# Performance work log

Measured on AMD Instinct MI355X. Metric: run time of the kernel, lower is better.

## Reference

```python
import math
import jax
import jax.numpy as jnp
from jax import lax

D_MODEL = 1024
BATCH = 4
SEQ = 8192
DEPTH = 2

CTX_LEN = 256
GRID_W = 64
N_MOD = 9
EPS = 1e-6
NEG_INF = -1e30
HALF_STEP = 0.5
D_FF = 2816
FOURIER_GROUPS = 4
FOURIER_GW = D_MODEL // 8
D_FOURIER = FOURIER_GROUPS * FOURIER_GW
D_CONV = D_MODEL // 2
CONV_W = 31
EV_IN = D_FOURIER + 2 * D_CONV
EV_OUT = D_FOURIER + D_CONV
HEAD_DIM = 64
ROPE_BASE = 10000.0
H_DIFF = 4
DIFF_QK = H_DIFF * 2 * HEAD_DIM
DIFF_V = H_DIFF * 2 * HEAD_DIM
H_WIN = 8
H_WIN_KV = 2
WIN_G = H_WIN // H_WIN_KV
WIN_Q = H_WIN * HEAD_DIM
WIN_KV = H_WIN_KV * HEAD_DIM
WINDOW = 128
Q_BLOCK = 128
SPAN = Q_BLOCK + 2 * WINDOW
OD_SPLITS = (DIFF_QK, 2 * DIFF_QK, 2 * DIFF_QK + DIFF_V, 2 * DIFF_QK + DIFF_V + WIN_Q, 2 * DIFF_QK + DIFF_V + WIN_Q + WIN_KV)
OD_IN = 2 * DIFF_QK + DIFF_V + WIN_Q + 2 * WIN_KV
OD_OUT = DIFF_V + WIN_Q


def rms_norm(x, g):
    xf = x.astype(jnp.float32)
    y = xf * lax.rsqrt(jnp.mean(xf * xf, axis=-1, keepdims=True) + EPS)
    return (y * g.astype(jnp.float32)).astype(x.dtype)


def layer_norm(x, g, b):
    xf = x.astype(jnp.float32)
    xc = xf - jnp.mean(xf, axis=-1, keepdims=True)
    var = jnp.mean(xc * xc, axis=-1, keepdims=True)
    return (xc * lax.rsqrt(var + EPS) * g.astype(jnp.float32) + b.astype(jnp.float32)).astype(x.dtype)


def swiglu(h, w_in, w_out):
    gate, up = jnp.split(h @ w_in, 2, axis=-1)
    return (jax.nn.silu(gate) * up) @ w_out


def axial_rope_tables(rows):
    t = jnp.arange(rows * GRID_W)
    row = (t // GRID_W).astype(jnp.float32)
    col = (t % GRID_W).astype(jnp.float32)
    axis_dim = HEAD_DIM // 2
    inv_freq = ROPE_BASE ** (-jnp.arange(0, axis_dim, 2, dtype=jnp.float32) / axis_dim)
    ang_r = row[:, None] * inv_freq[None, :]
    ang_c = col[:, None] * inv_freq[None, :]
    return (jnp.cos(ang_r), jnp.sin(ang_r), jnp.cos(ang_c), jnp.sin(ang_c))


def _rotate(x, cos, sin):
    x1, x2 = jnp.split(x, 2, axis=-1)
    return jnp.concatenate([x1 * cos - x2 * sin, x2 * cos + x1 * sin], axis=-1)


def apply_axial_rope(x, rope):
    shp = (x.shape[1],) + (1,) * (x.ndim - 3) + (-1,)
    cr, sr, cc, sc = (t.reshape(shp).astype(x.dtype) for t in rope)
    xr, xc = jnp.split(x, 2, axis=-1)
    return jnp.concatenate([_rotate(xr, cr, sr), _rotate(xc, cc, sc)], axis=-1)


def fourier_conv_mix(h, w_in, conv_w, conv_b, ln_g, ln_b, w_out):
    B, L, _ = h.shape
    a, g = jnp.split(h @ w_in, [D_FOURIER], axis=-1)
    af = a.astype(jnp.float32).reshape(B, L, FOURIER_GROUPS, FOURIER_GW)
    fa = jnp.fft.fft2(af, axes=(1, 3), norm='ortho').real.astype(h.dtype).reshape(B, L, D_FOURIER)
    u = g[..., :D_CONV] * jax.nn.sigmoid(g[..., D_CONV:])
    u = lax.conv_general_dilated(u, conv_w[:, None, :], window_strides=(1,),
                                 padding=[(CONV_W // 2, CONV_W // 2)],
                                 dimension_numbers=('NWC', 'WIO', 'NWC'),
                                 feature_group_count=D_CONV) + conv_b
    u = jax.nn.silu(layer_norm(u, ln_g, ln_b))
    return jnp.concatenate([fa, u], axis=-1) @ w_out


def diff_attend(q1, q2, k1, k2, v, lam):
    scale = HEAD_DIM ** -0.5
    p1 = jax.nn.softmax(jnp.einsum('bhqd,bhkd->bhqk', q1, k1).astype(jnp.float32) * scale, axis=-1)
    p2 = jax.nn.softmax(jnp.einsum('bhqd,bhkd->bhqk', q2, k2).astype(jnp.float32) * scale, axis=-1)
    return jnp.einsum('bhqk,bhkd->bhqd', (p1 - lam * p2).astype(v.dtype), v)


def sink_attend(q, k_ctx, v_ctx, sink, k_win=None, v_win=None, mask=None):
    scale = HEAD_DIM ** -0.5
    B, Q = q.shape[:2]
    n_ctx = k_ctx.shape[1]
    parts = [jnp.broadcast_to(sink.astype(jnp.float32)[None, :, :, None, None], (B, H_WIN_KV, WIN_G, Q, 1)),
             jnp.einsum('bqhgd,bkhd->bhgqk', q, k_ctx).astype(jnp.float32) * scale]
    if k_win is not None:
        s_w = jnp.einsum('bqhgd,bkhd->bhgqk', q, k_win).astype(jnp.float32) * scale
        parts.append(jnp.where(mask, s_w, NEG_INF))
    p = jax.nn.softmax(jnp.concatenate(parts, axis=-1), axis=-1).astype(v_ctx.dtype)
    out = jnp.einsum('bhgqk,bkhd->bqhgd', p[..., 1:1 + n_ctx], v_ctx)
    if k_win is not None:
        out = out + jnp.einsum('bhgqk,bkhd->bqhgd', p[..., 1 + n_ctx:], v_win)
    return out


def diff_window_mix(hx, hc, w_in, lam_vec, subln_g, sink, w_out, lam_init, rope, ctx_out):
    B, S, _ = hx.shape
    C = hc.shape[1]
    nb = S // Q_BLOCK
    lv = lam_vec.astype(jnp.float32)
    lam = jnp.exp(jnp.sum(lv[0] * lv[1])) - jnp.exp(jnp.sum(lv[2] * lv[3])) + lam_init
    sink_g = sink.reshape(H_WIN_KV, WIN_G)

    def project(h):
        L = h.shape[1]
        dq, dk, dv, wq, wk, wv = jnp.split(h @ w_in, OD_SPLITS, axis=-1)
        return (dq.reshape(B, L, H_DIFF, 2, HEAD_DIM), dk.reshape(B, L, H_DIFF, 2, HEAD_DIM),
                dv.reshape(B, L, H_DIFF, 2 * HEAD_DIM), wq.reshape(B, L, H_WIN_KV, WIN_G, HEAD_DIM),
                wk.reshape(B, L, H_WIN_KV, HEAD_DIM), wv.reshape(B, L, H_WIN_KV, HEAD_DIM))

    dqx, dkx, dvx, wqx, wkx, wvx = project(hx)
    dqc, dkc, dvc, wqc, wkc, wvc = project(hc)
    dqx, dkx, wqx, wkx = (apply_axial_rope(t, rope) for t in (dqx, dkx, wqx, wkx))

    dk_all = jnp.concatenate([dkc, dkx], axis=1)
    k1 = dk_all[:, :, :, 0].transpose(0, 2, 1, 3)
    k2 = dk_all[:, :, :, 1].transpose(0, 2, 1, 3)
    v_all = jnp.concatenate([dvc, dvx], axis=1).transpose(0, 2, 1, 3)

    def to_blocks(q):
        return q.reshape(B, nb, Q_BLOCK, H_DIFF, HEAD_DIM).transpose(1, 0, 3, 2, 4)

    o = lax.map(lambda qs: diff_attend(qs[0], qs[1], k1, k2, v_all, lam),
                (to_blocks(dqx[:, :, :, 0]), to_blocks(dqx[:, :, :, 1])))
    o = o.transpose(1, 0, 3, 2, 4).reshape(B, S, H_DIFF, 2 * HEAD_DIM)
    diff_x = (rms_norm(o, subln_g) * (1.0 - lam_init)).reshape(B, S, DIFF_V)

    kp = jnp.pad(wkx, ((0, 0), (WINDOW, WINDOW), (0, 0), (0, 0)))
    vp = jnp.pad(wvx, ((0, 0), (WINDOW, WINDOW), (0, 0), (0, 0)))
    qb = jnp.moveaxis(wqx.reshape(B, nb, Q_BLOCK, H_WIN_KV, WIN_G, HEAD_DIM), 1, 0)
    offs_q = jnp.arange(Q_BLOCK)
    offs_k = jnp.arange(SPAN)

    def win_block(args):
        i, q = args
        start = i * Q_BLOCK
        kw = lax.dynamic_slice_in_dim(kp, start, SPAN, axis=1)
        vw = lax.dynamic_slice_in_dim(vp, start, SPAN, axis=1)
        qpos = start + offs_q
        kpos = start - WINDOW + offs_k
        mask = (jnp.abs(kpos[None, :] - qpos[:, None]) <= WINDOW) & (kpos >= 0)[None, :] & (kpos < S)[None, :]
        return sink_attend(q, wkc, wvc, sink_g, kw, vw, mask)

    wo = lax.map(win_block, (jnp.arange(nb), qb))
    win_x = jnp.moveaxis(wo, 0, 1).reshape(B, S, WIN_Q)
    yx = jnp.concatenate([diff_x, win_x], axis=-1) @ w_out
    if not ctx_out:
        return yx, None

    oc = diff_attend(dqc[:, :, :, 0].transpose(0, 2, 1, 3), dqc[:, :, :, 1].transpose(0, 2, 1, 3),
                     dkc[:, :, :, 0].transpose(0, 2, 1, 3), dkc[:, :, :, 1].transpose(0, 2, 1, 3),
                     dvc.transpose(0, 2, 1, 3), lam)
    diff_c = (rms_norm(oc.transpose(0, 2, 1, 3), subln_g) * (1.0 - lam_init)).reshape(B, C, DIFF_V)
    win_c = sink_attend(wqc, wkc, wvc, sink_g).reshape(B, C, WIN_Q)
    yc = jnp.concatenate([diff_c, win_c], axis=-1) @ w_out
    return yx, yc


def _pre(h, g, m, s):
    return rms_norm(h, g) * (1 + m[3 * s + 1]) + m[3 * s]


def _post(h, y, g, m, s, w):
    return h + w * m[3 * s + 2] * rms_norm(y, g)


def setup_inputs(seed: int = 0) -> dict:
    key = jax.random.key(seed)
    ks = jax.random.split(key, 21)
    n_even = (DEPTH + 1) // 2
    n_odd = DEPTH // 2
    D = D_MODEL

    def nrm(k, shape, scale):
        return jax.random.normal(k, shape, jnp.float32) * scale

    return {
        'x': nrm(ks[0], (BATCH, SEQ, D), 1.0),
        'c': nrm(ks[1], (BATCH, D), 1.0),
        'ctx': nrm(ks[2], (BATCH, CTX_LEN, D), 1.0),
        'c_ctx': nrm(ks[3], (D,), 1.0),
        'w_mod': nrm(ks[4], (DEPTH, D, N_MOD * D), 0.5 * D ** -0.5),
        'b_mod': nrm(ks[5], (DEPTH, N_MOD * D), 0.02),
        'norm_pre': 1.0 + nrm(ks[6], (DEPTH, 3, D), 0.05),
        'norm_post': 1.0 + nrm(ks[7], (DEPTH, 3, D), 0.05),
        'ffn_w_in': nrm(ks[8], (DEPTH, 2, D, 2 * D_FF), D ** -0.5),
        'ffn_w_out': nrm(ks[9], (DEPTH, 2, D_FF, D), D_FF ** -0.5),
        'ev_w_in': nrm(ks[10], (n_even, D, EV_IN), D ** -0.5),
        'ev_conv_w': nrm(ks[11], (n_even, CONV_W, D_CONV), CONV_W ** -0.5),
        'ev_conv_b': nrm(ks[12], (n_even, D_CONV), 0.02),
        'ev_ln_g': 1.0 + nrm(ks[13], (n_even, D_CONV), 0.05),
        'ev_ln_b': nrm(ks[14], (n_even, D_CONV), 0.02),
        'ev_w_out': nrm(ks[15], (n_even, EV_OUT, D), EV_OUT ** -0.5),
        'od_w_in': nrm(ks[16], (n_odd, D, OD_IN), D ** -0.5),
        'od_lambda': nrm(ks[17], (n_odd, 4, HEAD_DIM), 0.1),
        'od_subln_g': 1.0 + nrm(ks[18], (n_odd, 2 * HEAD_DIM), 0.05),
        'od_sink': nrm(ks[19], (n_odd, H_WIN), 0.5),
        'od_w_out': nrm(ks[20], (n_odd, OD_OUT, D), OD_OUT ** -0.5),
    }


def reference(x, c, ctx, c_ctx, w_mod, b_mod, norm_pre, norm_post, ffn_w_in, ffn_w_out,
              ev_w_in, ev_conv_w, ev_conv_b, ev_ln_g, ev_ln_b, ev_w_out,
              od_w_in, od_lambda, od_subln_g, od_sink, od_w_out):
    B, n_tok, D = x.shape
    rows = n_tok // GRID_W
    rope = axial_rope_tables(rows)
    for l in range(DEPTH):
        last = l == DEPTH - 1
        odd = l % 2 == 1
        ctx_in = (not last) or odd
        ctx_out = not last
        mx = (jax.nn.silu(c) @ w_mod[l] + b_mod[l]).reshape(B, N_MOD, D).transpose(1, 0, 2)[:, :, None, :]
        mc = (jax.nn.silu(c_ctx) @ w_mod[l] + b_mod[l]).reshape(N_MOD, 1, 1, D)
        x = _post(x, swiglu(_pre(x, norm_pre[l, 0], mx, 0), ffn_w_in[l, 0], ffn_w_out[l, 0]),
                  norm_post[l, 0], mx, 0, HALF_STEP)
        if ctx_in:
            ctx = _post(ctx, swiglu(_pre(ctx, norm_pre[l, 0], mc, 0), ffn_w_in[l, 0], ffn_w_out[l, 0]),
                        norm_post[l, 0], mc, 0, HALF_STEP)
        hx = _pre(x, norm_pre[l, 1], mx, 1)
        j = l // 2
        if odd:
            hc = _pre(ctx, norm_pre[l, 1], mc, 1)
            lam_init = 0.8 - 0.6 * math.exp(-0.3 * l)
            yx, yc = diff_window_mix(hx, hc, od_w_in[j], od_lambda[j], od_subln_g[j], od_sink[j],
                                     od_w_out[j], lam_init, rope, ctx_out)
        else:
            yx = fourier_conv_mix(hx, ev_w_in[j], ev_conv_w[j], ev_conv_b[j], ev_ln_g[j], ev_ln_b[j], ev_w_out[j])
# ... rest of the reference not shown
```

## Files before the change

kernel.hip:

```cpp
#include <hip/hip_runtime.h>
#include <hip/hip_cooperative_groups.h>
#include <cstdio>
#include <cstdint>
namespace cg = cooperative_groups;
namespace pg8 {
#define PG8_LAS __attribute__((address_space(3)))
typedef unsigned short bf16_t;
typedef short bf16x8 __attribute__((ext_vector_type(8)));
typedef float f32x4 __attribute__((ext_vector_type(4)));
typedef unsigned u32x4 __attribute__((ext_vector_type(4)));
constexpr int BM = 256, BK = 64, HALF = 128, HTB = HALF * BK * 2  , STAGE_BYTES = 8 * HTB, NXCD = 8, WGM = 8;

__host__ __device__ __forceinline__ int lds_byte(int r, int c) { const int st = (r >> 4) * 2 + (c >> 5), rr = r & 15, cc = c & 31, ob = rr * 64 + cc * 2; return st * 1024 + (ob ^ (((ob >> 9) & 1) << 5)); }
__host__ __device__ __forceinline__ void stage_rc(int b, int& R, int& C) { const int st = b / 1024, sb = b % 1024, swz = sb ^ (((sb >> 9) & 1) << 5); R = (st >> 1) * 16 + swz / 64; C = (st & 1) * 32 + (swz % 64) / 2; }
__host__ __device__ __forceinline__ int perm32(int rho) { const int n = rho >> 4, i = rho & 15; return 8 * (i >> 2) + 4 * n + (i & 3); }

struct Unit { int pm, pn, ks; };
struct Gemm { const bf16_t* A; const bf16_t* Bt; int M, N, K, ld; };

struct StaticOrder {
    int nM, nN, nwg, G, c;
    __host__ __device__ void init(int M, int N, int G_, int c_) { nM = M / BM; nN = N / BM; nwg = nM * nN; G = G_; c = c_; }
    __host__ __device__ bool next(int i, Unit& u) const {
        const long L = (long)i * G + c; if (L >= nwg) return false;
// ... 11 lines not shown
typedef unsigned short bf16;
typedef unsigned char uchar;
typedef float f32x2_t __attribute__((ext_vector_type(2)));
typedef __bf16 bf16x2_t __attribute__((ext_vector_type(2)));
typedef float f32x4 __attribute__((ext_vector_type(4)));
typedef float f32x16 __attribute__((ext_vector_type(16)));
typedef unsigned u32x2 __attribute__((ext_vector_type(2)));
typedef unsigned u32x4 __attribute__((ext_vector_type(4)));
typedef short bf16x8 __attribute__((ext_vector_type(8)));
typedef short s16x4 __attribute__((ext_vector_type(4)));
#define MFMA32(a, b, c) __builtin_amdgcn_mfma_f32_32x32x16_bf16((a), (b), (c), 0, 0, 0)

DI unsigned pk2(float lo, float hi) { f32x2_t v = {lo, hi}; bf16x2_t b = __builtin_convertvector(v, bf16x2_t); return __builtin_bit_cast(unsigned, b); }
DI float bflo(unsigned w) { return __uint_as_float(w << 16); }
DI float bfhi(unsigned w) { return __uint_as_float(w & 0xffff0000u); }
DI float wave_sum(float v) {
#pragma unroll
    for (int o = 1; o < 64; o <<= 1) v += __shfl_xor(v, o);
    return v;
}
DI float sigm(float x) { return __builtin_amdgcn_rcpf(1.0f + __builtin_amdgcn_exp2f(-1.4426950408889634f * x)); }
DI float silu(float x) { return x * sigm(x); }

constexpr int DM = 1024, NB = 4, SEQ = 8192, CTX = 256, DFF = 2816;
constexpr int MX = NB * SEQ;
constexpr int MC = NB * CTX;
constexpr int MT = MX + MC;
constexpr int KV = CTX + SEQ;
constexpr float EPS = 1e-6f;
constexpr float LOG2E = 1.4426950408889634f;
constexpr float LAM_INIT = 0.35550906759096926f;

constexpr size_t MiB = 1u << 20;
constexpr size_t WS_MODP = 10 * MiB  , WS_MOD = 4 * MiB, WS_ROPE = 5 * MiB, WS_COST = 5 * MiB + 65536, WS_NSIN = 5 * MiB + 2 * 65536, WS_CTXR = 6 * MiB;
constexpr size_t WS_W1T = 16 * MiB, WS_W2T = 60 * MiB, WS_WEVIN = 82 * MiB, WS_WEVOUT = 86 * MiB, WS_WODIN = 88 * MiB, WS_WODOUT = 93 * MiB, WS_DFTC = 95 * MiB;
constexpr size_t WS_H = 96 * MiB, WS_Y = 162 * MiB, WS_BIG = 228 * MiB;
constexpr size_t WS_ACT = WS_BIG;
constexpr size_t WS_PQ = WS_BIG, WS_UG = 294 * MiB, WS_BDFT = 327 * MiB, WS_BDFTC = 359 * MiB, WS_DFTM = 360 * MiB;
constexpr size_t WS_DS = 424 * MiB;
constexpr size_t WS_QD = WS_BIG, WS_QW = 260 * MiB, WS_DK = 292 * MiB, WS_DVT = 325 * MiB, WS_WK = 358 * MiB, WS_WVT = 367 * MiB;
constexpr size_t WS_XF = 410 * MiB;
constexpr size_t WS_YS = 488 * MiB;
constexpr size_t WS_END = 510 * MiB;
constexpr size_t W1T_SZ = (size_t)2 * DFF * DM, W2T_SZ = (size_t)DM * DFF;

constexpr int LDS_BYTES = 147456;

struct Args { const float* in[21]; float* out; unsigned char* ws; int ph_lo, ph_hi; };
enum { I_X = 0, I_C, I_CTX, I_CCTX, I_WMOD, I_BMOD, I_NPRE, I_NPOST, I_FWIN, I_FWOUT, I_EVWIN, I_EVCW, I_EVCB, I_EVLNG, I_EVLNB, I_EVWOUT, I_ODWIN, I_ODLAM, I_ODSUBG, I_ODSINK, I_ODWOUT };

namespace pg8 {
struct EpiY {
    static constexpr bool PERM = true, AFTER_DRAIN = false;
    GAS bf16_t* O; int ldc; float sc; int dft; int L; int rowbase; int slab;
    __device__ __forceinline__ void operator()(const f32x4 (&acc)[2][2][4][2], const Unit& u, int wr, int wc, int fr, int fq) const {
        const int row0 = u.pm * BM + wr * 64 + fr;
        GAS bf16_t* base; int colt;
        if (dft) { base = O + (size_t)(rowbase + (u.pn >> 1) * L) * ldc + (u.pn & 1) * 256; colt = 0; } else { base = O + (size_t)u.ks * slab; colt = u.pn * BM; }
        const int col0 = colt + wc * 32 + 8 * fq;
#pragma unroll
        for (int ai = 0; ai < 2; ++ai)
#pragma unroll
            for (int m = 0; m < 4; ++m) { GAS bf16_t* rowp = base + (size_t)(row0 + ai * HALF + m * 16) * ldc + col0;
#pragma unroll
                for (int bj = 0; bj < 2; ++bj) { const f32x4 v0 = acc[ai][bj][m][0] * sc, v1 = acc[ai][bj][m][1] * sc;
                    u32x4 w; w.x = pk2(v0[0], v0[1]); w.y = pk2(v0[2], v0[3]); w.z = pk2(v1[0], v1[1]); w.w = pk2(v1[2], v1[3]);
// ... 300 lines not shown
            wt[(size_t)(g * 128 + lane) * 1024 + k] = (bf16)(pk2(p0, 0.f) & 0xffff);
            wt[(size_t)(g * 128 + 64 + lane) * 1024 + k] = (bf16)(pk2(p1, 0.f) & 0xffff);
            wt[(size_t)(512 + g * 128 + lane) * 1024 + k] = (bf16)(pk2(q0, 0.f) & 0xffff);
            wt[(size_t)(512 + g * 128 + 64 + lane) * 1024 + k] = (bf16)(pk2(q1, 0.f) & 0xffff);
            continue;
        }
        it -= N_PQ;
        if (it < N_COS) { const int mm = it * 64 + lane; float s, c; sincospif((float)mm * (1.0f / 4096.0f), &s, &c);
            WSP(bf16, WS_COST)[mm] = (bf16)(pk2(c, 0.f) & 0xffff); WSP(bf16, WS_NSIN)[mm] = (bf16)(pk2(-s, 0.f) & 0xffff); continue; }
        it -= N_COS;
        if (it < N_DFTC) { const int idx = it * 64 + lane, j = idx >> 8, kk = idx & 255; float v;
            if (kk <= 128) v = cospif((float)((j * kk) & 255) * (1.0f / 128.0f)); else v = -sinpif((float)((j * (kk - 128)) & 255) * (1.0f / 128.0f));
            WSP(bf16, WS_DFTC)[idx] = (bf16)(pk2(v, 0.f) & 0xffff); continue; }
        it -= N_DFTC;
        { const int idx = it * 64 + lane, p = idx >> 4, i = idx & 15; const float inv = powf(10000.0f, -(float)i * (1.0f / 16.0f)); const float ang = (float)p * inv;
            f32x2_t cs; cs.x = cosf(ang); cs.y = sinf(ang); WSP(f32x2_t, WS_ROPE)[idx] = cs; }
    }
}

DI void phase_modred(const Ctx& C) {
    const GAS float* mp = WSP(float, WS_MODP); GAS float* mo = WSP(float, WS_MOD);
    for (int idx = C.blk * 512 + C.tid; idx < 2 * 5 * 9216; idx += C.G * 512) {
        const int l = idx / 46080, rem = idx % 46080, mi = rem / 9216, n = rem % 9216;
        float s = INP(I_BMOD)[l * 9216 + n];
#pragma unroll
        for (int kc = 0; kc < 16; ++kc) s += mp[((size_t)(kc * 2 + l) * 5 + mi) * 9216 + n];
        mo[idx] = s;
    }
}

DI void phase_e(const Ctx& C, int nslab, int has_post, int pl, int ps, float pw, int has_pre, int ql, int qs, int nrows,
                const GAS float* xsrc, const GAS float* csrc, GAS float* xdst, GAS float* cdst, bool xs16, bool xd16) {
    const int lane = C.lane;
#define ECOL(j) (512 * ((j) >> 1) + 8 * lane + 4 * ((j) & 1))
    const int xpb = (MX + C.G - 1) / C.G, cpb = nrows > MX ? (MC + C.G - 1) / C.G : 0, total = xpb + cpb;
    const GAS float* mod = WSP(float, WS_MOD); const GAS bf16* Y = WSP(bf16, WS_Y); const GAS bf16* YS = WSP(bf16, WS_YS); GAS bf16* H = WSP(bf16, WS_H);
    f32x4 gpo[4], gpr[4], gt[4], sc[4], sh[4]; int cur = -1;
#pragma unroll
    for (int j = 0; j < 4; ++j) {
        gpo[j] = has_post ? *(const GAS f32x4*)(INP(I_NPOST) + (pl * 3 + ps) * 1024 + ECOL(j)) : (f32x4){0.f, 0.f, 0.f, 0.f};
        gpr[j] = has_pre ? *(const GAS f32x4*)(INP(I_NPRE) + (ql * 3 + qs) * 1024 + ECOL(j)) : (f32x4){0.f, 0.f, 0.f, 0.f};
        gt[j] = sc[j] = sh[j] = (f32x4){0.f, 0.f, 0.f, 0.f};
    }
    f32x4 vN[4], vM[4]; u32x2 yN[4], yM[4];
#define E_ROW(i) ((i) < xpb ? C.blk * xpb + (i) : MX + C.blk * cpb + ((i) - xpb))
#define E_LOAD(i, V, Yw) do { const int row_ = E_ROW(i); const bool isx_ = row_ < MX; \
        if (isx_ && xs16) { const GAS bf16* s16_ = (const GAS bf16*)xsrc + (size_t)row_ * 1024; \
            _Pragma("unroll") for (int q = 0; q < 2; ++q) { const u32x4 w_ = __builtin_nontemporal_load((const GAS u32x4*)(s16_ + ECOL(2 * q))); V[2 * q] = (f32x4){bflo(w_.x), bfhi(w_.x), bflo(w_.y), bfhi(w_.y)}; V[2 * q + 1] = (f32x4){bflo(w_.z), bfhi(w_.z), bflo(w_.w), bfhi(w_.w)}; } } \
        else { const GAS float* src_ = isx_ ? xsrc + (size_t)row_ * 1024 : csrc + (size_t)(row_ - MX) * 1024; \
            _Pragma("unroll") for (int j = 0; j < 4; ++j) V[j] = __builtin_nontemporal_load((const GAS f32x4*)(src_ + ECOL(j))); } \
        if (has_post && (isx_ || nslab == 0)) { _Pragma("unroll") for (int q = 0; q < 2; ++q) { const u32x4 w_ = __builtin_nontemporal_load((const GAS u32x4*)(Y + (size_t)row_ * 1024 + ECOL(2 * q))); Yw[2 * q] = (u32x2){w_.x, w_.y}; Yw[2 * q + 1] = (u32x2){w_.z, w_.w}; } } } while (0)
    int i = C.wave;
    if (i < total) E_LOAD(i, vN, yN);
    if (i + 8 < total) E_LOAD(i + 8, vM, yM);
    for (; i < total; i += 8) {
        const int row = E_ROW(i);
        const bool isx = row < MX; const int mi = isx ? (row >> 13) : 4;
        f32x4 v[4]; u32x2 yw[4];
#pragma unroll
        for (int j = 0; j < 4; ++j) { v[j] = vN[j]; yw[j] = yN[j]; vN[j] = vM[j]; yN[j] = yM[j]; }
        if (i + 16 < total) E_LOAD(i + 16, vM, yM);
        if (mi != cur) { cur = mi;
#pragma unroll
            for (int j = 0; j < 4; ++j) {
                if (has_post) gt[j] = *(const GAS f32x4*)(mod + (size_t)(pl * 5 + mi) * 9216 + (3 * ps + 2) * 1024 + ECOL(j));
                if (has_pre) { sc[j] = *(const GAS f32x4*)(mod + (size_t)(ql * 5 + mi) * 9216 + (3 * qs + 1) * 1024 + ECOL(j));
                               sh[j] = *(const GAS f32x4*)(mod + (size_t)(ql * 5 + mi) * 9216 + (3 * qs) * 1024 + ECOL(j)); }
            } }
        if (has_post) {
            f32x4 y[4]; float ss = 0.f;
#pragma unroll
            for (int j = 0; j < 4; ++j) {
                if (isx || nslab == 0) { y[j] = (f32x4){bflo(yw[j].x), bfhi(yw[j].x), bflo(yw[j].y), bfhi(yw[j].y)}; }
                else { y[j] = (f32x4){0.f, 0.f, 0.f, 0.f};
                    for (int s = 0; s < nslab; ++s) { const u32x2 w = *(const GAS u32x2*)(YS + ((size_t)s * MC + (row - MX)) * 1024 + ECOL(j)); y[j] += (f32x4){bflo(w.x), bfhi(w.x), bflo(w.y), bfhi(w.y)}; } }
                ss += (y[j][0] * y[j][0] + y[j][1] * y[j][1]) + (y[j][2] * y[j][2] + y[j][3] * y[j][3]); }
            const float r = rsqrtf(wave_sum(ss) * (1.0f / 1024.0f) + EPS);
            if (isx && xd16) { GAS bf16* d16 = (GAS bf16*)xdst + (size_t)row * 1024;
#pragma unroll
                for (int q = 0; q < 2; ++q) { u32x4 w;
                    { const int j = 2 * q; v[j] += pw * gt[j] * ((y[j] * r) * gpo[j]); w.x = pk2(v[j][0], v[j][1]); w.y = pk2(v[j][2], v[j][3]); v[j] = (f32x4){bflo(w.x), bfhi(w.x), bflo(w.y), bfhi(w.y)}; }
                    { const int j = 2 * q + 1; v[j] += pw * gt[j] * ((y[j] * r) * gpo[j]); w.z = pk2(v[j][0], v[j][1]); w.w = pk2(v[j][2], v[j][3]); v[j] = (f32x4){bflo(w.z), bfhi(w.z), bflo(w.w), bfhi(w.w)}; }
                    __builtin_nontemporal_store(w, (GAS u32x4*)(d16 + ECOL(2 * q))); }
            } else { GAS float* dst = isx ? xdst + (size_t)row * 1024 : cdst + (size_t)(row - MX) * 1024;
#pragma unroll
                for (int j = 0; j < 4; ++j) { v[j] += pw * gt[j] * ((y[j] * r) * gpo[j]); __builtin_nontemporal_store(v[j], (GAS f32x4*)(dst + ECOL(j))); } }
        }
        if (has_pre) {
            float ss = 0.f;
#pragma unroll
            for (int j = 0; j < 4; ++j) ss += (v[j][0] * v[j][0] + v[j][1] * v[j][1]) + (v[j][2] * v[j][2] + v[j][3] * v[j][3]);
            const float r = rsqrtf(wave_sum(ss) * (1.0f / 1024.0f) + EPS);
#pragma unroll
            for (int q = 0; q < 2; ++q) { const f32x4 h0 = ((v[2 * q] * r) * gpr[2 * q]) * (1.0f + sc[2 * q]) + sh[2 * q], h1 = ((v[2 * q + 1] * r) * gpr[2 * q + 1]) * (1.0f + sc[2 * q + 1]) + sh[2 * q + 1];
                u32x4 w; w.x = pk2(h0[0], h0[1]); w.y = pk2(h0[2], h0[3]); w.z = pk2(h1[0], h1[1]); w.w = pk2(h1[2], h1[3]); *(GAS u32x4*)(H + (size_t)row * 1024 + ECOL(2 * q)) = w; }
        }
    }
#undef E_ROW
#undef E_LOAD
#undef ECOL
}

DI void phase_dftm(const Ctx& C) {
    GAS bf16* D = WSP(bf16, WS_DFTM);
    for (int ch = C.blk * 512 + C.tid; ch < 4096 * 1024; ch += C.G * 512) {
        const int j = ch >> 10, kc = ch & 1023;
        float e[8];
#pragma unroll
        for (int i = 0; i < 8; ++i) { const int kk = 8 * kc + i;
            const float rev = (float)((j * (kk & 4095)) & 8191) * (1.0f / 8192.0f);
            e[i] = (kk < 4096) ? __builtin_amdgcn_cosf(rev) : __builtin_amdgcn_sinf(rev); }
        u32x4 w; w.x = pk2(e[0], e[1]); w.y = pk2(e[2], e[3]); w.z = pk2(e[4], e[5]); w.w = pk2(e[6], e[7]);
        *(GAS u32x4*)(D + (size_t)ch * 8) = w;
    }
}
DI void phase_unfold(const Ctx& C) {
    const GAS bf16* DS = WSP(bf16, WS_DS); const GAS bf16* PQ = WSP(bf16, WS_PQ); GAS bf16* MIX = WSP(bf16, WS_H);
    constexpr size_t SL = (size_t)4096 * 2048; constexpr float SC = 1.0f / 1024.0f;
    for (int it = C.blk * 512 + C.tid; it < 4096 * 256; it += C.G * 512) {
        const int j = it >> 8, n = (it & 255) * 8, b = n >> 9, ch = n & 511;
        const u32x4 c = *(const GAS u32x4*)(DS + (size_t)j * 2048 + n), s = *(const GAS u32x4*)(DS + SL + (size_t)j * 2048 + n);
        const u32x4 e = *(const GAS u32x4*)(PQ + ((size_t)b * SEQ + 4096) * 1024 + ch);
        const float sg = (j & 1) ? -1.0f : 1.0f;
        const unsigned cw[4] = {c.x, c.y, c.z, c.w}, sw[4] = {s.x, s.y, s.z, s.w}, ew[4] = {e.x, e.y, e.z, e.w};
        unsigned o1[4], o2[4];
#pragma unroll
        for (int q = 0; q < 4; ++q) { const float c0 = bflo(cw[q]) + sg * bflo(ew[q]), c1 = bfhi(cw[q]) + sg * bfhi(ew[q]), s0 = bflo(sw[q]), s1 = bfhi(sw[q]);
            o1[q] = pk2((c0 - s0) * SC, (c1 - s1) * SC); o2[q] = pk2((c0 + s0) * SC, (c1 + s1) * SC); }
        *(GAS u32x4*)(MIX + ((size_t)b * SEQ + j) * 1024 + ch) = (u32x4){o1[0], o1[1], o1[2], o1[3]};
        if (j > 0) *(GAS u32x4*)(MIX + ((size_t)b * SEQ + SEQ - j) * 1024 + ch) = (u32x4){o2[0], o2[1], o2[2], o2[3]};
    }
    LAS float* red = (LAS float*)C.lds;
    for (int nc = C.blk; nc < 256; nc += C.G) {
        const int n = nc * 8, b = n >> 9, ch = n & 511;
        float acc[8];
#pragma unroll
        for (int i = 0; i < 8; ++i) acc[i] = 0.f;
        for (int l = C.tid; l < SEQ; l += 512) { const u32x4 p = *(const GAS u32x4*)(PQ + ((size_t)b * SEQ + l) * 1024 + ch);
            acc[0] += bflo(p.x); acc[1] += bfhi(p.x); acc[2] += bflo(p.y); acc[3] += bfhi(p.y); acc[4] += bflo(p.z); acc[5] += bfhi(p.z); acc[6] += bflo(p.w); acc[7] += bfhi(p.w); }
        const float sg = (C.tid & 1) ? -1.0f : 1.0f;
#pragma unroll
        for (int i = 0; i < 8; ++i) { const float t = wave_sum(acc[i] * sg); if (C.lane == 0) red[C.wave * 8 + i] = t; }
        __syncthreads();
        if (C.tid < 8) { float t = 0.f;
#pragma unroll
            for (int wv = 0; wv < 8; ++wv) t += red[wv * 8 + C.tid];
            MIX[((size_t)b * SEQ + 4096) * 1024 + ch + C.tid] = (bf16)(pk2(t * SC, 0.f) & 0xffff); }
        __syncthreads();
    }
}

DI void fold_tiles(const Ctx& C, const GAS bf16* PQ, int rowbase, int L, GAS bf16* Bt, bool jf) {
    LAS bf16* sm = (LAS bf16*)C.lds;
    const int nkb = L / 64, ntiles = 8 * nkb, half = L / 2;
    const int rl = C.tid >> 3, c8 = C.tid & 7;
    for (int tile = C.blk; tile < ntiles; tile += C.G) {
        const int nb = tile / nkb, kb = tile % nkb, n0 = nb * 256, b = n0 >> 9, ch0 = n0 & 511, kk = kb * 64 + rl;
        int colb, l1, l2; bool has2; float sg, sa = 1.f;
        if (jf) {
            if (kk < half) { colb = ch0; l1 = kk; l2 = L - kk; has2 = (kk != 0); sg = 1.f; }
            else { colb = 512 + ch0; l1 = kk - half; l2 = L - l1; has2 = (kk != half); sg = -1.f; if (kk == half) sa = 0.f; }
        } else {
            if (kk <= half) { colb = ch0; l1 = kk; l2 = L - kk; has2 = (kk != 0 && kk != half); sg = 1.f; }
            else { colb = 512 + ch0; l1 = kk - half; l2 = L - l1; has2 = true; sg = -1.f; }
        }
        if (!has2) { l2 = l1; sg = 0.f; }
        u32x4 a[4], bb[4];
#pragma unroll
        for (int q = 0; q < 4; ++q) { a[q] = *(const GAS u32x4*)(PQ + (size_t)(rowbase + b * L + l1) * 1024 + colb + 64 * q + 8 * c8);
                                      bb[q] = *(const GAS u32x4*)(PQ + (size_t)(rowbase + b * L + l2) * 1024 + colb + 64 * q + 8 * c8); }
#pragma unroll
        for (int q = 0; q < 4; ++q) {
            float f[8];
            f[0] = sa * bflo(a[q].x) + sg * bflo(bb[q].x); f[1] = sa * bfhi(a[q].x) + sg * bfhi(bb[q].x); f[2] = sa * bflo(a[q].y) + sg * bflo(bb[q].y); f[3] = sa * bfhi(a[q].y) + sg * bfhi(bb[q].y);
            f[4] = sa * bflo(a[q].z) + sg * bflo(bb[q].z); f[5] = sa * bfhi(a[q].z) + sg * bfhi(bb[q].z); f[6] = sa * bflo(a[q].w) + sg * bflo(bb[q].w); f[7] = sa * bfhi(a[q].w) + sg * bfhi(bb[q].w);
#pragma unroll
            for (int i = 0; i < 8; ++i) sm[(64 * q + 8 * c8 + i) * 72 + rl] = (bf16)(pk2(f[i], 0.f) & 0xffff);
        }
        __syncthreads();
#pragma unroll
        for (int q = 0; q < 4; ++q) { const u32x4 o = *(const LAS u32x4*)(sm + (64 * q + rl) * 72 + 8 * c8);
            *(GAS u32x4*)(Bt + (size_t)(n0 + 64 * q + rl) * L + kb * 64 + 8 * c8) = o; }
        __syncthreads();
    }
}
DI void phase_conv(const Ctx& C) {
    LAS float* cw = (LAS float*)(C.lds + 16384);
    for (int i = C.tid; i < 31 * 512; i += 512) cw[i] = INP(I_EVCW)[i];
    __syncthreads();
    const GAS bf16* UG = WSP(bf16, WS_UG); GAS bf16* MIX = WSP(bf16, WS_H);
    const int lane = C.lane, c0 = 8 * lane;
    f32x4 bias0 = *(const GAS f32x4*)(INP(I_EVCB) + c0), bias1 = *(const GAS f32x4*)(INP(I_EVCB) + c0 + 4);
    f32x4 lg0 = *(const GAS f32x4*)(INP(I_EVLNG) + c0), lg1 = *(const GAS f32x4*)(INP(I_EVLNG) + c0 + 4);
    f32x4 lb0 = *(const GAS f32x4*)(INP(I_EVLNB) + c0), lb1 = *(const GAS f32x4*)(INP(I_EVLNB) + c0 + 4);
    const int rpb = (MT + C.G - 1) / C.G, row0 = C.blk * rpb, row1 = (row0 + rpb < MT) ? row0 + rpb : MT;
    for (int row = row0 + C.wave; row < row1; row += 8) {
        int sb, l, L;
        if (row < MX) { sb = row & ~8191; l = row & 8191; L = SEQ; } else { sb = MX + ((row - MX) & ~255); l = (row - MX) & 255; L = CTX; }
        f32x4 a0 = bias0, a1 = bias1;
#pragma unroll 8
        for (int tap = 0; tap < 31; ++tap) {
            const int lp = l + tap - 15; const bool ok = lp >= 0 && lp < L; const int lc = ok ? lp : l;
            const u32x4 u = *(const GAS u32x4*)(UG + (size_t)(sb + lc) * 512 + c0);
            const float z = ok ? 1.0f : 0.0f;
            const f32x4 w0 = *(const LAS f32x4*)(cw + tap * 512 + c0) * z, w1 = *(const LAS f32x4*)(cw + tap * 512 + c0 + 4) * z;
            a0 += w0 * (f32x4){bflo(u.x), bfhi(u.x), bflo(u.y), bfhi(u.y)};
            a1 += w1 * (f32x4){bflo(u.z), bfhi(u.z), bflo(u.w), bfhi(u.w)};
        }
        const float mean = wave_sum((a0[0] + a0[1]) + (a0[2] + a0[3]) + (a1[0] + a1[1]) + (a1[2] + a1[3])) * (1.0f / 512.0f);
        a0 -= mean; a1 -= mean;
        const float var = wave_sum((a0[0] * a0[0] + a0[1] * a0[1]) + (a0[2] * a0[2] + a0[3] * a0[3]) + (a1[0] * a1[0] + a1[1] * a1[1]) + (a1[2] * a1[2] + a1[3] * a1[3])) * (1.0f / 512.0f);
        const float r = rsqrtf(var + EPS);
        a0 = a0 * r * lg0 + lb0; a1 = a1 * r * lg1 + lb1;
        u32x4 o; o.x = pk2(silu(a0[0]), silu(a0[1])); o.y = pk2(silu(a0[2]), silu(a0[3])); o.z = pk2(silu(a1[0]), silu(a1[1])); o.w = pk2(silu(a1[2]), silu(a1[3]));
        *(GAS u32x4*)(MIX + (size_t)row * 1024 + 512 + c0) = o;
// ... 395 lines not shown
    case 16: phase_e(C, 11, 1, 1, 0, 0.5f, 1, 1, 1, MT, xout, cres, xout, cres, true, true); break;
    case 20: phase_e(C, 0, 1, 1, 1, 1.0f, 1, 1, 2, MX, xout, cres, WSP(float, WS_XF), cres, true, true); break;
    case 23: phase_e(C, 0, 1, 1, 2, 0.5f, 0, 0, 0, MX, WSP(float, WS_XF), cres, xout, cres, true, false); break;
    case 3: case 11: case 14: case 21: {
        const int idx = ph == 3 ? 0 : ph == 11 ? 1 : ph == 14 ? 2 : 3, M = ph == 21 ? MX : MT;
        Gemm g{(bf16_t*)WSP(bf16_t, WS_H), (bf16_t*)WSP(bf16_t, WS_W1T) + (size_t)idx * W1T_SZ, M, 2 * DFF, DM, DM}; StaticOrder S; S.init(M, 2 * DFF, C.G, C.blk);
        EpiSwiGLU E{WSP(bf16_t, WS_ACT)};
        gemm_phase<EpiSwiGLU, StaticOrder, true, true>(C.lds, g, S, E);
    } break;
    case 4: case 12: case 15: case 22: case 9: case 19: case 8: {
        const int nrep = (ph == 19 || ph == 22) ? 1 : 2;
#pragma unroll 1
        for (int rep = 0; rep < nrep; ++rep) {
            const bf16_t* A; const bf16_t* Bt; int M = MX, N = DM, K = DM, ld = DM, nsplit = 1;
            GAS bf16_t* O = WSP(bf16_t, WS_Y); float sc = 1.0f; int dft = 0, L = 0, rowbase = 0, slab = 0, ldc = DM;
            if (ph == 9) { A = (bf16_t*)WSP(bf16_t, WS_H); Bt = (bf16_t*)WSP(bf16_t, WS_WEVOUT); }
            else if (ph == 19) { A = (bf16_t*)WSP(bf16_t, WS_H); Bt = (bf16_t*)WSP(bf16_t, WS_WODOUT); }
            else if (ph == 8) { A = (bf16_t*)WSP(bf16_t, WS_DFTM); Bt = (bf16_t*)WSP(bf16_t, WS_BDFT); M = 4096; N = 2048; K = 4096; ld = SEQ; nsplit = 2; O = WSP(bf16_t, WS_DS); ldc = 2048; slab = 4096 * 2048; }
            else { const int idx = ph == 4 ? 0 : ph == 12 ? 1 : ph == 15 ? 2 : 3; A = (bf16_t*)WSP(bf16_t, WS_ACT); Bt = (bf16_t*)WSP(bf16_t, WS_W2T) + (size_t)idx * W2T_SZ; K = DFF; ld = DFF; }
            if (rep == 1) {
                if (ph == 8) { A = (bf16_t*)WSP(bf16_t, WS_DFTC); Bt = (bf16_t*)WSP(bf16_t, WS_BDFTC); M = CTX; K = CTX; ld = CTX; nsplit = 1; O = WSP(bf16_t, WS_H); ldc = DM; slab = 0; sc = 0.005524271728019903f; dft = 1; L = CTX; rowbase = MX; }
                else { A += (size_t)MX * ld; M = MC; nsplit = ld / 256; K = 256; O = WSP(bf16_t, WS_YS); slab = MC * DM; }
            }
            const EpiY E{O, ldc, sc, dft, L, rowbase, slab};
            const Gemm g{A, Bt, M, N, K, ld}; Order2 S; S.init2(M, N, C.G, C.blk, nsplit);
            gemm_phase<EpiY, Order2, true, true>(C.lds, g, S, E);
        }
    } break;
    case 6: {
        Gemm g{(bf16_t*)WSP(bf16_t, WS_H), (bf16_t*)WSP(bf16_t, WS_WEVIN), MT, 2048, DM, DM}; StaticOrder S; S.init(MT, 2048, C.G, C.blk);
        EpiEvIn E{WSP(bf16_t, WS_PQ), WSP(bf16_t, WS_UG)};
        gemm_phase<EpiEvIn, StaticOrder, true, true>(C.lds, g, S, E);
    } break;
    case 7: fold_tiles(C, WSP(bf16, WS_PQ), 0, SEQ, WSP(bf16, WS_BDFT), true); fold_tiles(C, WSP(bf16, WS_PQ), MX, CTX, WSP(bf16, WS_BDFTC), false); phase_conv(C); break;
    case 24: phase_unfold(C); break;
    case 17: {
        Gemm g{(bf16_t*)WSP(bf16_t, WS_H), (bf16_t*)WSP(bf16_t, WS_WODIN), MT, 2304, DM, DM}; StaticOrder S; S.init(MT, 2304, C.G, C.blk);
        EpiOdIn E{WSP(bf16_t, WS_QD), WSP(bf16_t, WS_QW), WSP(bf16_t, WS_DK), WSP(bf16_t, WS_DVT), WSP(bf16_t, WS_WK), WSP(bf16_t, WS_WVT), WSP(const f32x2_t, WS_ROPE)};
        gemm_phase<EpiOdIn, StaticOrder, true, true>(C.lds, g, S, E);
    } break;
    case 18: phase_attn(C); break;
    default: break;
    }
}

__global__ void __launch_bounds__(512, 2) fwd_kernel(Args a) {
    extern __shared__ __attribute__((aligned(16))) unsigned char lds_raw[];
    Ctx C;
    C.lds = (LAS uchar*)lds_raw; C.tid = threadIdx.x; C.lane = C.tid & 63; C.wave = __builtin_amdgcn_readfirstlane(C.tid >> 6);
    C.G = gridDim.x; C.blk = blockIdx.x; C.in = a.in; C.out = a.out; C.ws = a.ws;
    const int lo_ = a.ph_lo, hi_ = a.ph_hi;
    volatile LAS unsigned* bar_st = (volatile LAS unsigned*)((LAS uchar*)lds_raw + 131072 + 352);
    if (threadIdx.x < 2) bar_st[threadIdx.x] = 0u;
    __syncthreads();
    const XcdBarrier xbar = xcd_barrier_post((unsigned*)a.ws, bar_st);
#define PHASE(k, dosync) if (lo_ <= (k) && (k) < hi_) { \
        { int t = threadIdx.x, g = gridDim.x, bk = blockIdx.x; unsigned char* w = a.ws; float* o = a.out; unsigned lo = 0; \
          asm volatile("" : "+v"(t), "+s"(g), "+s"(bk), "+s"(w), "+s"(o), "+s"(lo)); \
          C.tid = t; C.lane = t & 63; C.wave = __builtin_amdgcn_readfirstlane(t >> 6); C.G = __builtin_amdgcn_readfirstlane(g); C.blk = __builtin_amdgcn_readfirstlane(bk); \
          C.ws = (unsigned char*)uniform_ptr((unsigned long long)w); C.out = (float*)uniform_ptr((unsigned long long)o); C.lds = (LAS uchar*)lds_raw + __builtin_amdgcn_readfirstlane(lo); } \
        run_phase<k>(C); __syncthreads(); if ((dosync) == 2) cg::this_grid().sync(); else if ((dosync) == 1) xcd_barrier(xbar); }
    PHASE(0, 1) PHASE(1, 1) PHASE(2, 1) PHASE(3, 1) PHASE(4, 1) PHASE(5, 1) PHASE(6, 1) PHASE(7, 1) PHASE(8, 1) PHASE(24, 1) PHASE(9, 1) PHASE(10, 1) PHASE(11, 1)
    PHASE(12, 1) PHASE(13, 1) PHASE(14, 1) PHASE(15, 1) PHASE(16, 1) PHASE(17, 1) PHASE(18, 1) PHASE(19, 1) PHASE(20, 1) PHASE(21, 1) PHASE(22, 1) PHASE(23, 0)
#undef PHASE
    if (a.ph_hi < 0) cg::this_grid().sync();
}

// ... 26 lines not shown
```

Measured before the change: 4.323 ms.

## Split alternating-sign column sum into parallel partials and simplify elementwise column mapping

Moves the alternating-sign sequence reduction (the Nyquist DFT bin) out of the serial per-channel loop in the unfold phase. Phase 7 now computes 128-row partial sums across all blocks into a small workspace, and the unfold phase does only a short 64-term final sum. This spreads a reduction that previously used only 256 work items with long strided loops across more parallel work. Separately, phase_e's column mapping changes from 16-byte interleaved accesses to contiguous 256-element strides with 8-byte bf16 loads and stores, which may change coalescing and vector width.

After: 4.268 ms, median of 3. No clear change (-1.3%).

```diff
diff --git a/kernel.hip b/kernel.hip
--- a/kernel.hip
+++ b/kernel.hip
@@ -67,6 +67,7 @@
 constexpr float LAM_INIT = 0.35550906759096926f;
 
 constexpr size_t MiB = 1u << 20;
+constexpr size_t WS_ALTP = 2 * MiB;
 constexpr size_t WS_MODP = 10 * MiB  , WS_MOD = 4 * MiB, WS_ROPE = 5 * MiB, WS_COST = 5 * MiB + 65536, WS_NSIN = 5 * MiB + 2 * 65536, WS_CTXR = 6 * MiB;
 constexpr size_t WS_W1T = 16 * MiB, WS_W2T = 60 * MiB, WS_WEVIN = 82 * MiB, WS_WEVOUT = 86 * MiB, WS_WODIN = 88 * MiB, WS_WODOUT = 93 * MiB, WS_DFTC = 95 * MiB;
 constexpr size_t WS_H = 96 * MiB, WS_Y = 162 * MiB, WS_BIG = 228 * MiB;
@@ -433,24 +434,23 @@
 DI void phase_e(const Ctx& C, int nslab, int has_post, int pl, int ps, float pw, int has_pre, int ql, int qs, int nrows,
                 const GAS float* xsrc, const GAS float* csrc, GAS float* xdst, GAS float* cdst, bool xs16, bool xd16) {
     const int lane = C.lane;
-#define ECOL(j) (512 * ((j) >> 1) + 8 * lane + 4 * ((j) & 1))
     const int xpb = (MX + C.G - 1) / C.G, cpb = nrows > MX ? (MC + C.G - 1) / C.G : 0, total = xpb + cpb;
     const GAS float* mod = WSP(float, WS_MOD); const GAS bf16* Y = WSP(bf16, WS_Y); const GAS bf16* YS = WSP(bf16, WS_YS); GAS bf16* H = WSP(bf16, WS_H);
     f32x4 gpo[4], gpr[4], gt[4], sc[4], sh[4]; int cur = -1;
 #pragma unroll
     for (int j = 0; j < 4; ++j) {
-        gpo[j] = has_post ? *(const GAS f32x4*)(INP(I_NPOST) + (pl * 3 + ps) * 1024 + ECOL(j)) : (f32x4){0.f, 0.f, 0.f, 0.f};
-        gpr[j] = has_pre ? *(const GAS f32x4*)(INP(I_NPRE) + (ql * 3 + qs) * 1024 + ECOL(j)) : (f32x4){0.f, 0.f, 0.f, 0.f};
+        gpo[j] = has_post ? *(const GAS f32x4*)(INP(I_NPOST) + (pl * 3 + ps) * 1024 + 256 * j + 4 * lane) : (f32x4){0.f, 0.f, 0.f, 0.f};
+        gpr[j] = has_pre ? *(const GAS f32x4*)(INP(I_NPRE) + (ql * 3 + qs) * 1024 + 256 * j + 4 * lane) : (f32x4){0.f, 0.f, 0.f, 0.f};
         gt[j] = sc[j] = sh[j] = (f32x4){0.f, 0.f, 0.f, 0.f};
     }
     f32x4 vN[4], vM[4]; u32x2 yN[4], yM[4];
 #define E_ROW(i) ((i) < xpb ? C.blk * xpb + (i) : MX + C.blk * cpb + ((i) - xpb))
 #define E_LOAD(i, V, Yw) do { const int row_ = E_ROW(i); const bool isx_ = row_ < MX; \
         if (isx_ && xs16) { const GAS bf16* s16_ = (const GAS bf16*)xsrc + (size_t)row_ * 1024; \
-            _Pragma("unroll") for (int q = 0; q < 2; ++q) { const u32x4 w_ = __builtin_nontemporal_load((const GAS u32x4*)(s16_ + ECOL(2 * q))); V[2 * q] = (f32x4){bflo(w_.x), bfhi(w_.x), bflo(w_.y), bfhi(w_.y)}; V[2 * q + 1] = (f32x4){bflo(w_.z), bfhi(w_.z), bflo(w_.w), bfhi(w_.w)}; } } \
+            _Pragma("unroll") for (int j = 0; j < 4; ++j) { const u32x2 w_ = __builtin_nontemporal_load((const GAS u32x2*)(s16_ + 256 * j + 4 * lane)); V[j] = (f32x4){bflo(w_.x), bfhi(w_.x), bflo(w_.y), bfhi(w_.y)}; } } \
         else { const GAS float* src_ = isx_ ? xsrc + (size_t)row_ * 1024 : csrc + (size_t)(row_ - MX) * 1024; \
-            _Pragma("unroll") for (int j = 0; j < 4; ++j) V[j] = __builtin_nontemporal_load((const GAS f32x4*)(src_ + ECOL(j))); } \
-        if (has_post && (isx_ || nslab == 0)) { _Pragma("unroll") for (int q = 0; q < 2; ++q) { const u32x4 w_ = __builtin_nontemporal_load((const GAS u32x4*)(Y + (size_t)row_ * 1024 + ECOL(2 * q))); Yw[2 * q] = (u32x2){w_.x, w_.y}; Yw[2 * q + 1] = (u32x2){w_.z, w_.w}; } } } while (0)
+            _Pragma("unroll") for (int j = 0; j < 4; ++j) V[j] = __builtin_nontemporal_load((const GAS f32x4*)(src_ + 256 * j + 4 * lane)); } \
+        if (has_post && (isx_ || nslab == 0)) { _Pragma("unroll") for (int j = 0; j < 4; ++j) Yw[j] = __builtin_nontemporal_load((const GAS u32x2*)(Y + (size_t)row_ * 1024 + 256 * j + 4 * lane)); } } while (0)
     int i = C.wave;
     if (i < total) E_LOAD(i, vN, yN);
     if (i + 8 < total) E_LOAD(i + 8, vM, yM);
@@ -464,9 +464,9 @@
         if (mi != cur) { cur = mi;
 #pragma unroll
             for (int j = 0; j < 4; ++j) {
-                if (has_post) gt[j] = *(const GAS f32x4*)(mod + (size_t)(pl * 5 + mi) * 9216 + (3 * ps + 2) * 1024 + ECOL(j));
-                if (has_pre) { sc[j] = *(const GAS f32x4*)(mod + (size_t)(ql * 5 + mi) * 9216 + (3 * qs + 1) * 1024 + ECOL(j));
-                               sh[j] = *(const GAS f32x4*)(mod + (size_t)(ql * 5 + mi) * 9216 + (3 * qs) * 1024 + ECOL(j)); }
+                if (has_post) gt[j] = *(const GAS f32x4*)(mod + (size_t)(pl * 5 + mi) * 9216 + (3 * ps + 2) * 1024 + 256 * j + 4 * lane);
+                if (has_pre) { sc[j] = *(const GAS f32x4*)(mod + (size_t)(ql * 5 + mi) * 9216 + (3 * qs + 1) * 1024 + 256 * j + 4 * lane);
+                               sh[j] = *(const GAS f32x4*)(mod + (size_t)(ql * 5 + mi) * 9216 + (3 * qs) * 1024 + 256 * j + 4 * lane); }
             } }
         if (has_post) {
             f32x4 y[4]; float ss = 0.f;
@@ -474,18 +474,16 @@
             for (int j = 0; j < 4; ++j) {
                 if (isx || nslab == 0) { y[j] = (f32x4){bflo(yw[j].x), bfhi(yw[j].x), bflo(yw[j].y), bfhi(yw[j].y)}; }
                 else { y[j] = (f32x4){0.f, 0.f, 0.f, 0.f};
-                    for (int s = 0; s < nslab; ++s) { const u32x2 w = *(const GAS u32x2*)(YS + ((size_t)s * MC + (row - MX)) * 1024 + ECOL(j)); y[j] += (f32x4){bflo(w.x), bfhi(w.x), bflo(w.y), bfhi(w.y)}; } }
+                    for (int s = 0; s < nslab; ++s) { const u32x2 w = *(const GAS u32x2*)(YS + ((size_t)s * MC + (row - MX)) * 1024 + 256 * j + 4 * lane); y[j] += (f32x4){bflo(w.x), bfhi(w.x), bflo(w.y), bfhi(w.y)}; } }
                 ss += (y[j][0] * y[j][0] + y[j][1] * y[j][1]) + (y[j][2] * y[j][2] + y[j][3] * y[j][3]); }
             const float r = rsqrtf(wave_sum(ss) * (1.0f / 1024.0f) + EPS);
             if (isx && xd16) { GAS bf16* d16 = (GAS bf16*)xdst + (size_t)row * 1024;
 #pragma unroll
-                for (int q = 0; q < 2; ++q) { u32x4 w;
-                    { const int j = 2 * q; v[j] += pw * gt[j] * ((y[j] * r) * gpo[j]); w.x = pk2(v[j][0], v[j][1]); w.y = pk2(v[j][2], v[j][3]); v[j] = (f32x4){bflo(w.x), bfhi(w.x), bflo(w.y), bfhi(w.y)}; }
-                    { const int j = 2 * q + 1; v[j] += pw * gt[j] * ((y[j] * r) * gpo[j]); w.z = pk2(v[j][0], v[j][1]); w.w = pk2(v[j][2], v[j][3]); v[j] = (f32x4){bflo(w.z), bfhi(w.z), bflo(w.w), bfhi(w.w)}; }
-                    __builtin_nontemporal_store(w, (GAS u32x4*)(d16 + ECOL(2 * q))); }
+                for (int j = 0; j < 4; ++j) { v[j] += pw * gt[j] * ((y[j] * r) * gpo[j]); u32x2 w; w.x = pk2(v[j][0], v[j][1]); w.y = pk2(v[j][2], v[j][3]); __builtin_nontemporal_store(w, (GAS u32x2*)(d16 + 256 * j + 4 * lane));
+                    v[j] = (f32x4){bflo(w.x), bfhi(w.x), bflo(w.y), bfhi(w.y)}; }
             } else { GAS float* dst = isx ? xdst + (size_t)row * 1024 : cdst + (size_t)(row - MX) * 1024;
 #pragma unroll
-                for (int j = 0; j < 4; ++j) { v[j] += pw * gt[j] * ((y[j] * r) * gpo[j]); __builtin_nontemporal_store(v[j], (GAS f32x4*)(dst + ECOL(j))); } }
+                for (int j = 0; j < 4; ++j) { v[j] += pw * gt[j] * ((y[j] * r) * gpo[j]); __builtin_nontemporal_store(v[j], (GAS f32x4*)(dst + 256 * j + 4 * lane)); } }
         }
         if (has_pre) {
             float ss = 0.f;
@@ -493,13 +491,12 @@
             for (int j = 0; j < 4; ++j) ss += (v[j][0] * v[j][0] + v[j][1] * v[j][1]) + (v[j][2] * v[j][2] + v[j][3] * v[j][3]);
             const float r = rsqrtf(wave_sum(ss) * (1.0f / 1024.0f) + EPS);
 #pragma unroll
-            for (int q = 0; q < 2; ++q) { const f32x4 h0 = ((v[2 * q] * r) * gpr[2 * q]) * (1.0f + sc[2 * q]) + sh[2 * q], h1 = ((v[2 * q + 1] * r) * gpr[2 * q + 1]) * (1.0f + sc[2 * q + 1]) + sh[2 * q + 1];
-                u32x4 w; w.x = pk2(h0[0], h0[1]); w.y = pk2(h0[2], h0[3]); w.z = pk2(h1[0], h1[1]); w.w = pk2(h1[2], h1[3]); *(GAS u32x4*)(H + (size_t)row * 1024 + ECOL(2 * q)) = w; }
+            for (int j = 0; j < 4; ++j) { const f32x4 h = ((v[j] * r) * gpr[j]) * (1.0f + sc[j]) + sh[j];
+                u32x2 w; w.x = pk2(h[0], h[1]); w.y = pk2(h[2], h[3]); *(GAS u32x2*)(H + (size_t)row * 1024 + 256 * j + 4 * lane) = w; }
         }
     }
 #undef E_ROW
 #undef E_LOAD
-#undef ECOL
 }
 
 DI void phase_dftm(const Ctx& C) {
@@ -531,23 +528,12 @@
         *(GAS u32x4*)(MIX + ((size_t)b * SEQ + j) * 1024 + ch) = (u32x4){o1[0], o1[1], o1[2], o1[3]};
         if (j > 0) *(GAS u32x4*)(MIX + ((size_t)b * SEQ + SEQ - j) * 1024 + ch) = (u32x4){o2[0], o2[1], o2[2], o2[3]};
     }
-    LAS float* red = (LAS float*)C.lds;
-    for (int nc = C.blk; nc < 256; nc += C.G) {
-        const int n = nc * 8, b = n >> 9, ch = n & 511;
-        float acc[8];
-#pragma unroll
-        for (int i = 0; i < 8; ++i) acc[i] = 0.f;
-        for (int l = C.tid; l < SEQ; l += 512) { const u32x4 p = *(const GAS u32x4*)(PQ + ((size_t)b * SEQ + l) * 1024 + ch);
-            acc[0] += bflo(p.x); acc[1] += bfhi(p.x); acc[2] += bflo(p.y); acc[3] += bfhi(p.y); acc[4] += bflo(p.z); acc[5] += bfhi(p.z); acc[6] += bflo(p.w); acc[7] += bfhi(p.w); }
-        const float sg = (C.tid & 1) ? -1.0f : 1.0f;
-#pragma unroll
-        for (int i = 0; i < 8; ++i) { const float t = wave_sum(acc[i] * sg); if (C.lane == 0) red[C.wave * 8 + i] = t; }
-        __syncthreads();
-        if (C.tid < 8) { float t = 0.f;
-#pragma unroll
-            for (int wv = 0; wv < 8; ++wv) t += red[wv * 8 + C.tid];
-            MIX[((size_t)b * SEQ + 4096) * 1024 + ch + C.tid] = (bf16)(pk2(t * SC, 0.f) & 0xffff); }
-        __syncthreads();
+    const GAS float* AP = WSP(float, WS_ALTP);
+    for (int idx = C.blk * 512 + C.tid; idx < 4 * 512; idx += C.G * 512) {
+        const int b = idx >> 9, ch = idx & 511; float t = 0.f;
+#pragma unroll 8
+        for (int r = 0; r < 64; ++r) t += AP[(size_t)(b * 64 + r) * 512 + ch];
+        MIX[((size_t)b * SEQ + 4096) * 1024 + ch] = (bf16)(pk2(t * SC, 0.f) & 0xffff);
     }
 }
 
@@ -582,6 +568,30 @@
 #pragma unroll
         for (int q = 0; q < 4; ++q) { const u32x4 o = *(const LAS u32x4*)(sm + (64 * q + rl) * 72 + 8 * c8);
             *(GAS u32x4*)(Bt + (size_t)(n0 + 64 * q + rl) * L + kb * 64 + 8 * c8) = o; }
+        __syncthreads();
+    }
+}
+DI void altsum_partials(const Ctx& C) {
+    const GAS bf16* PQ = WSP(bf16, WS_PQ); GAS float* AP = WSP(float, WS_ALTP);
+    LAS float* red = (LAS float*)C.lds;
+    for (int item = C.blk; item < 256; item += C.G) {
+        const int b = item >> 6, r0 = (item & 63) * 128;
+        float acc[8];
+#pragma unroll
+        for (int i = 0; i < 8; ++i) acc[i] = 0.f;
+        u32x4 p[16];
+#pragma unroll
+        for (int i = 0; i < 16; ++i) p[i] = *(const GAS u32x4*)(PQ + ((size_t)b * SEQ + r0 + C.wave + 8 * i) * 1024 + 8 * C.lane);
+#pragma unroll
+        for (int i = 0; i < 16; ++i) { acc[0] += bflo(p[i].x); acc[1] += bfhi(p[i].x); acc[2] += bflo(p[i].y); acc[3] += bfhi(p[i].y); acc[4] += bflo(p[i].z); acc[5] += bfhi(p[i].z); acc[6] += bflo(p[i].w); acc[7] += bfhi(p[i].w); }
+        const float sg = (C.wave & 1) ? -1.0f : 1.0f;
+#pragma unroll
+        for (int i = 0; i < 8; ++i) red[(C.wave * 64 + C.lane) * 8 + i] = acc[i] * sg;
+        __syncthreads();
+        { float t = 0.f;
+#pragma unroll
+          for (int wv = 0; wv < 8; ++wv) t += red[wv * 512 + C.tid];
+          AP[(size_t)item * 512 + C.tid] = t; }
         __syncthreads();
     }
 }
@@ -1043,7 +1053,7 @@
         EpiEvIn E{WSP(bf16_t, WS_PQ), WSP(bf16_t, WS_UG)};
         gemm_phase<EpiEvIn, StaticOrder, true, true>(C.lds, g, S, E);
     } break;
-    case 7: fold_tiles(C, WSP(bf16, WS_PQ), 0, SEQ, WSP(bf16, WS_BDFT), true); fold_tiles(C, WSP(bf16, WS_PQ), MX, CTX, WSP(bf16, WS_BDFTC), false); phase_conv(C); break;
+    case 7: fold_tiles(C, WSP(bf16, WS_PQ), 0, SEQ, WSP(bf16, WS_BDFT), true); fold_tiles(C, WSP(bf16, WS_PQ), MX, CTX, WSP(bf16, WS_BDFTC), false); altsum_partials(C); phase_conv(C); break;
     case 24: phase_unfold(C); break;
     case 17: {
         Gemm g{(bf16_t*)WSP(bf16_t, WS_H), (bf16_t*)WSP(bf16_t, WS_WODIN), MT, 2304, DM, DM}; StaticOrder S; S.init(MT, 2304, C.G, C.blk);
```
